# Kernel optimization log

Hardware: AMD Instinct MI355X
Metric: run time of the kernel (lower is better)

## Reference

```python
"""One inference step of a hybrid causal decoder trunk (YOCO-style dual path), DEPTH layers.

Layers 0..N_A-1 use a multi-scale causal pooling mixer. Layers N_A..DEPTH-1 use LongNet-style
dilated sliding-window attention with ALiBi. All of them read ONE shared K/V, computed once from
the residual stream after the last pooling layer (after its second half-step FFN).
Every layer is: half-step SwiGLU FFN, token mixer, half-step SwiGLU FFN. Each sub-layer is
wrapped by RMSNorm before and after (sandwich norm), and the post-norm output is added to the
residual with weight 1/2 (FFNs) or 1 (mixer).

Inputs:
  x_prompt   (BATCH, SEQ, D_MODEL)               new prompts, positions 0..SEQ-1
  x_sample   (DEC_BATCH, DEC_SEQ, D_MODEL)       new tokens, positions PAST_LEN..PAST_LEN+DEC_SEQ-1
  state_pool (N_A, DEC_BATCH, POOL_BUF, D_MODEL) last POOL_BUF pooling-input rows of each pooling layer
  cache_k, cache_v (DEC_BATCH, KV_BUF, N_HEADS, HEAD_DIM)
             last KV_BUF = min(MAX_WINDOW, PAST_LEN) rows of the shared K/V (contiguous window buffer)
  followed by the weights.
Output tuple:
  y_prompt (BATCH, SEQ, D_MODEL)
  y_sample (DEC_BATCH, DEC_SEQ, D_MODEL)
  new_state_pool_prompt (N_A, BATCH, POOL_BUF, D_MODEL)
  new_cache_k_prompt, new_cache_v_prompt (BATCH, min(MAX_WINDOW, SEQ), N_HEADS, HEAD_DIM)
  new_state_pool_sample (N_A, DEC_BATCH, POOL_BUF, D_MODEL)
  new_cache_k_sample, new_cache_v_sample (DEC_BATCH, KV_BUF, N_HEADS, HEAD_DIM)
"""
import jax, jax.numpy as jnp
from jax import lax

D_MODEL = 1024
BATCH = 8
SEQ = 2048
DEPTH = 4
DEC_BATCH = 32
DEC_SEQ = 8
PAST_LEN = 8192

N_A = DEPTH // 2
N_B = DEPTH - N_A
POOL_WINDOWS = (2, 4, 8, 16)
N_POOL_GROUPS = len(POOL_WINDOWS)
POOL_GROUP_DIM = D_MODEL // N_POOL_GROUPS
POOL_BUF = max(POOL_WINDOWS) - 1
HEAD_DIM = 64
N_HEADS = D_MODEL // HEAD_DIM
DIL_GROUPS = ((128, 1), (512, 4), (2048, 16))
N_DIL = len(DIL_GROUPS)
MAX_WINDOW = max(w for w, _ in DIL_GROUPS)
BAND = max(w // d for w, d in DIL_GROUPS)
D_FF = 2816
RMS_EPS = 1e-6
NEG_INF = -1e30
ATTN_SCALE = HEAD_DIM ** -0.5


def alibi_slopes(n):
    return 2.0 ** (-8.0 * jnp.arange(1, n + 1, dtype=jnp.float32) / n)


def rmsnorm(x, g):
    xf = x.astype(jnp.float32)
    y = xf * lax.rsqrt(jnp.mean(xf * xf, axis=-1, keepdims=True) + RMS_EPS)
    return (y * g.astype(jnp.float32)).astype(x.dtype)


def swiglu(x, w_gate, w_up, w_down):
    return (jax.nn.silu(x @ w_gate) * (x @ w_up)) @ w_down


def causal_multiscale_pool(u, prev, pos0):
    b, s, _ = u.shape
    n_prev = prev.shape[1]
    ext = jnp.concatenate([prev, u], axis=1).astype(jnp.float32)
    csum = jnp.pad(jnp.cumsum(ext, axis=1), ((0, 0), (1, 0), (0, 0)))
    end = n_prev + jnp.arange(s) + 1
    pos = pos0 + jnp.arange(s)
    groups = []
    for gi, win in enumerate(POOL_WINDOWS):
        ch = slice(gi * POOL_GROUP_DIM, (gi + 1) * POOL_GROUP_DIM)
        tot = csum[:, end, ch] - csum[:, jnp.maximum(end - win, 0), ch]
        cnt = jnp.minimum(pos + 1, win).astype(jnp.float32)
        groups.append(tot / cnt[None, :, None])
    pooled = jnp.stack(groups, axis=2)
    return pooled - u.astype(jnp.float32).reshape(b, s, N_POOL_GROUPS, POOL_GROUP_DIM)


def pool_mixer(hn, prev, pos0, w_in, w_grp, scale, w_out):
    b, s, d = hn.shape
    u = hn @ w_in
    z = causal_multiscale_pool(u, prev, pos0).astype(hn.dtype)
    z = jnp.einsum('bsgc,gcd->bsgd', z, w_grp).reshape(b, s, d)
    y = (z * scale) @ w_out
    rows = jnp.concatenate([prev, u], axis=1)[:, -POOL_BUF:]
    return y, rows


def softmax_stats(s):
    m = jnp.max(s, axis=-1, keepdims=True)
    p = jnp.exp(s - m)
    l = jnp.sum(p, axis=-1, keepdims=True)
    return p / l, (m + jnp.log(l))[..., 0]


def dilated_band_attn(q, k, v, dil, n_steps, slopes):
    b, s, h, dh = q.shape
    blk = dil * BAND
    sp = -(-s // blk) * blk
    n = sp // dil
    nb = n // BAND

    def split(t):
        t = jnp.pad(t, ((0, 0), (0, sp - s), (0, 0), (0, 0)))
        t = t.reshape(b, n, dil, h, dh).transpose(0, 2, 1, 3, 4)
        return t.reshape(b, dil, nb, BAND, h, dh)

    def with_prev(t):
        prev = jnp.pad(t, ((0, 0), (0, 0), (1, 0), (0, 0), (0, 0), (0, 0)))[:, :, :-1]
        return jnp.concatenate([prev, t], axis=3)

    qb = split(q)
    kk = with_prev(split(k))
    vv = with_prev(split(v))
    sc = jnp.einsum('brnqhe,brnkhe->brnhqk', qb, kk).astype(jnp.float32) * ATTN_SCALE
    qi = jnp.arange(BAND)[:, None]
    ki = jnp.arange(2 * BAND)[None, :]
    step = qi + BAND - ki
    kstep = jnp.arange(nb)[:, None, None] * BAND + ki[None] - BAND
    valid = (step >= 0)[None] & (step <= n_steps)[None] & (kstep >= 0)
    bias = -slopes[:, None, None] * (step * dil).astype(jnp.float32)[None]
    sc = jnp.where(valid[:, None], sc + bias, NEG_INF)
    p, lse = softmax_stats(sc)
    o = jnp.einsum('brnhqk,brnkhe->brnqhe', p.astype(v.dtype), vv)
    o = o.reshape(b, dil, n, h, dh).transpose(0, 2, 1, 3, 4).reshape(b, sp, h, dh)[:, :s]
    lse = lse.transpose(0, 1, 2, 4, 3).reshape(b, dil, n, h).transpose(0, 2, 1, 3).reshape(b, sp, h)[:, :s]
    return o, lse


def dilated_gather_attn(q, k_all, v_all, n_past, dil, n_steps, slopes):
    t = q.shape[1]
    dist = jnp.arange(n_steps + 1) * dil
    idx = n_past + jnp.arange(t)[:, None] - dist[None, :]
    valid = idx >= 0
    idx = jnp.maximum(idx, 0)
    kg = k_all[:, idx]
    vg = v_all[:, idx]
    sc = jnp.einsum('bthe,btkhe->bhtk', q, kg).astype(jnp.float32) * ATTN_SCALE
    sc = sc - slopes[:, None, None] * dist.astype(jnp.float32)[None, None, :]
    sc = jnp.where(valid[None, None], sc, NEG_INF)
    p, lse = softmax_stats(sc)
    o = jnp.einsum('bhtk,btkhe->bthe', p.astype(v_all.dtype), vg)
    return o, lse.transpose(0, 2, 1)


def dilated_mixer(hn, w_q, w_o, k_all, v_all, n_past, banded, slopes):
    b, s, d = hn.shape
    q = (hn @ w_q).reshape(b, s, N_DIL, N_HEADS, HEAD_DIM)
    outs, lses = [], []
    for gi, (win, dil) in enumerate(DIL_GROUPS):
        if banded:
            o, lse = dilated_band_attn(q[:, :, gi], k_all, v_all, dil, win // dil, slopes)
        else:
            o, lse = dilated_gather_attn(q[:, :, gi], k_all, v_all, n_past, dil, win // dil, slopes)
        outs.append(o)
        lses.append(lse)
    wts = jax.nn.softmax(jnp.stack(lses), axis=0)
    o = jnp.sum(wts[..., None] * jnp.stack(outs).astype(jnp.float32), axis=0)
    return o.reshape(b, s, d).astype(hn.dtype) @ w_o


def trunk(x, pool_prev, k_past, v_past, pos0, norm_g, ffn_w_gate, ffn_w_up, ffn_w_down,
          pool_w_in, pool_w_grp, pool_scale, pool_w_out, kv_norm, w_k, w_v, attn_w_q, attn_w_o):
    b, s, _ = x.shape
    slopes = alibi_slopes(N_HEADS)
    banded = k_past is None
    h = x
    pool_rows = []
    k_all = v_all = None
    n_past = 0
    buf = 0
    for layer in range(DEPTH):
        if layer == N_A:
            kvn = rmsnorm(h, kv_norm)
            k_new = (kvn @ w_k).reshape(b, s, N_HEADS, HEAD_DIM)
            v_new = (kvn @ w_v).reshape(b, s, N_HEADS, HEAD_DIM)
            if banded:
                k_all, v_all = k_new, v_new
                buf = min(MAX_WINDOW, s)
            else:
                n_past = k_past.shape[1]
                k_all = jnp.concatenate([k_past, k_new], axis=1)
                v_all = jnp.concatenate([v_past, v_new], axis=1)
                buf = n_past
        g = norm_g[layer]
        f = swiglu(rmsnorm(h, g[0]), ffn_w_gate[layer, 0], ffn_w_up[layer, 0], ffn_w_down[layer, 0])
        h = h + 0.5 * rmsnorm(f, g[1])
        hn = rmsnorm(h, g[2])
        if layer < N_A:
            y, rows = pool_mixer(hn, pool_prev[layer], pos0, pool_w_in[layer], pool_w_grp[layer],
                                 pool_scale[layer], pool_w_out[layer])
            pool_rows.append(rows)
        else:
            j = layer - N_A
            y = dilated_mixer(hn, attn_w_q[j], attn_w_o[j], k_all, v_all, n_past, banded, slopes)
        h = h + rmsnorm(y, g[3])
        f = swiglu(rmsnorm(h, g[4]), ffn_w_gate[layer, 1], ffn_w_up[layer, 1], ffn_w_down[layer, 1])
        h = h + 0.5 * rmsnorm(f, g[5])
    return h, jnp.stack(pool_rows), k_all[:, -buf:], v_all[:, -buf:]


def setup_inputs(seed: int = 0) -> dict:
    key = jax.random.key(seed)
    ks = jax.random.split(key, 20)
    nrm = jax.random.normal
    kv_buf = min(MAX_WINDOW, PAST_LEN)
    d, f, c = D_MODEL, D_FF, POOL_GROUP_DIM
    return {
        'x_prompt': nrm(ks[0], (BATCH, SEQ, d), jnp.float32),
        'x_sample': nrm(ks[1], (DEC_BATCH, DEC_SEQ, d), jnp.float32),
        'state_pool': nrm(ks[2], (N_A, DEC_BATCH, POOL_BUF, d), jnp.float32),
        'cache_k': nrm(ks[3], (DEC_BATCH, kv_buf, N_HEADS, HEAD_DIM), jnp.float32),
        'cache_v': nrm(ks[4], (DEC_BATCH, kv_buf, N_HEADS, HEAD_DIM), jnp.float32),
        'norm_g': 1.0 + 0.05 * nrm(ks[5], (DEPTH, 6, d), jnp.float32),
        'ffn_w_gate': nrm(ks[6], (DEPTH, 2, d, f), jnp.float32) * d ** -0.5,
        'ffn_w_up': nrm(ks[7], (DEPTH, 2, d, f), jnp.float32) * d ** -0.5,
        'ffn_w_down': nrm(ks[8], (DEPTH, 2, f, d), jnp.float32) * f ** -0.5,
        'pool_w_in': nrm(ks[9], (N_A, d, d), jnp.float32) * d ** -0.5,
        'pool_w_grp': nrm(ks[10], (N_A, N_POOL_GROUPS, c, c), jnp.float32) * c ** -0.5,
        'pool_scale': 1.0 + 0.1 * nrm(ks[11], (N_A, d), jnp.float32),
        'pool_w_out': nrm(ks[12], (N_A, d, d), jnp.float32) * d ** -0.5,
        'kv_norm': 1.0 + 0.05 * nrm(ks[13], (d,), jnp.float32),
        'w_k': nrm(ks[14], (d, d), jnp.float32) * d ** -0.5,
        'w_v': nrm(ks[15], (d, d), jnp.float32) * d ** -0.5,
        'attn_w_q': nrm(ks[16], (N_B, d, N_DIL * d), jnp.float32) * d ** -0.5,
        'attn_w_o': nrm(ks[17], (N_B, d, d), jnp.float32) * d ** -0.5,
    }


def reference(x_prompt, x_sample, state_pool, cache_k, cache_v, norm_g, ffn_w_gate, ffn_w_up,
              ffn_w_down, pool_w_in, pool_w_grp, pool_scale, pool_w_out, kv_norm, w_k, w_v,
              attn_w_q, attn_w_o):
    empty_pool = jnp.zeros((N_A, x_prompt.shape[0], 0, D_MODEL), x_prompt.dtype)
    y_prompt, pool_p, k_p, v_p = trunk(
        x_prompt, empty_pool, None, None, 0, norm_g, ffn_w_gate, ffn_w_up, ffn_w_down,
        pool_w_in, pool_w_grp, pool_scale, pool_w_out, kv_norm, w_k, w_v, attn_w_q, attn_w_o)
    y_sample, pool_s, k_s, v_s = trunk(
        x_sample, state_pool, cache_k, cache_v, PAST_LEN, norm_g, ffn_w_gate, ffn_w_up, ffn_w_down,
        pool_w_in, pool_w_grp, pool_scale, pool_w_out, kv_norm, w_k, w_v, attn_w_q, attn_w_o)
    return (y_prompt, y_sample, pool_p, k_p, v_p, pool_s, k_s, v_s)
```

## Files before the change

kernel.hip:

```cpp
#include <hip/hip_runtime.h>
#include <hip/hip_cooperative_groups.h>
#include <cstdio>
#include <cstdint>
namespace cg = cooperative_groups;

#ifndef REP_GEMM
#define REP_GEMM 1
#endif
#ifndef REP_ATTN
#define REP_ATTN 1
#endif
#ifndef REP_PRO
#define REP_PRO 1
#endif
#ifndef PROBE_SLOT
#define PROBE_SLOT -1
#endif
#ifndef PROBE_LMIN
#define PROBE_LMIN 0
#endif
#ifndef PROBE_LMAX
#define PROBE_LMAX 3
#endif
#ifndef PROBE_AMODE
// ... 54 lines not shown
struct Unit { const char* A; const char* B; int nt, pm, pn, ks; };

struct Sched {
    const char* A; const char* Bt; int ld, nN, nwgP, G, c, nsplit, ntf;
    __device__ __forceinline__ void init(const bf16_t* A_, const bf16_t* Bt_, int N, int K, int nsplit_, int G_, int c_) {
        A = (const char*)A_; Bt = (const char*)Bt_; ld = K; nN = N / BM; nwgP = 64 * nN; G = G_; c = c_; nsplit = nsplit_; ntf = K / BK; }
    int sfirst = 0;
    __device__ __forceinline__ bool next(int i, Unit& u) const {
        long L = (long)i * G + c; const size_t tstep = (size_t)BM * ld * 2;
        if (sfirst) { const bool hasS = c < nN * nsplit; if (i > (hasS ? 1 : 0)) return false; L = (hasS && i == 0) ? (long)nwgP + c : (long)c; }
        if (L < nwgP) {
            int wgid = (int)L; { const int q = nwgP / 8, xcd = wgid % 8, off = wgid / 8; wgid = xcd * q + off; }
            const int nig = 8 * nN, gid = wgid / nig, fm = gid * 8;
            u.pm = fm + ((wgid % nig) % 8); u.pn = (wgid % nig) / 8; u.ks = 0; u.nt = ntf;
            u.A = A + (size_t)u.pm * tstep; u.B = Bt + (size_t)u.pn * tstep; return true;
        }
        L -= nwgP; if (L >= (long)nN * nsplit) return false;
        u.pm = 64; u.pn = (int)(L % nN); u.ks = (int)(L / nN); u.nt = ntf / nsplit;
        const size_t koff = (size_t)u.ks * u.nt * (BK * 2);
        u.A = A + 64 * tstep + koff; u.B = Bt + (size_t)u.pn * tstep + koff; return true;
    }
};

__device__ __forceinline__ float silu_mul(float g, float u) { return g * u * __builtin_amdgcn_rcpf(1.0f + __expf(-g)); }

struct EpiSwiglu {
    static constexpr bool PERM = true, AFTER_DRAIN = false;
    bf16_t* O; const float* R;
    __device__ __forceinline__ void operator()(const f32x4 (&acc)[2][2][4][2], const Unit& u, int wr, int wc, int fr, int fq) const {
        asm volatile("" : "+v"(fr), "+v"(fq));
        const int col0 = u.pn * HALF + wc * 32 + 8 * fq;
#pragma unroll
        for (int ai = 0; ai < 2; ++ai)
#pragma unroll
            for (int m = 0; m < 4; ++m) {
                const int grow = u.pm * BM + ai * HALF + wr * 64 + m * 16 + fr; const float rs = R[grow];
                bf16_t* rowp = O + (size_t)grow * FF + col0;
                const f32x4 g0 = acc[ai][0][m][0] * rs, g1 = acc[ai][0][m][1] * rs, u0 = acc[ai][1][m][0] * rs, u1 = acc[ai][1][m][1] * rs;
                u32x4 w;
                w.x = pk2(silu_mul(g0[0], u0[0]), silu_mul(g0[1], u0[1])); w.y = pk2(silu_mul(g0[2], u0[2]), silu_mul(g0[3], u0[3]));
                w.z = pk2(silu_mul(g1[0], u1[0]), silu_mul(g1[1], u1[1])); w.w = pk2(silu_mul(g1[2], u1[2]), silu_mul(g1[3], u1[3]));
                *(u32x4*)rowp = w;
            }
    }
};
struct EpiQ {
    static constexpr bool PERM = true, AFTER_DRAIN = false;
    bf16_t* O; float scale; const float* R;
    __device__ __forceinline__ void operator()(const f32x4 (&acc)[2][2][4][2], const Unit& u, int wr, int wc, int fr, int fq) const {
        asm volatile("" : "+v"(fr), "+v"(fq));
        const int col0 = u.pn * BM + wc * 32 + 8 * fq;
#pragma unroll
        for (int ai = 0; ai < 2; ++ai)
#pragma unroll
            for (int m = 0; m < 4; ++m) {
                const int grow = u.pm * BM + ai * HALF + wr * 64 + m * 16 + fr; const float rs = scale * R[grow];
                bf16_t* rowp = O + (size_t)grow * NQ + col0;
#pragma unroll
                for (int bj = 0; bj < 2; ++bj) { const f32x4 v0 = acc[ai][bj][m][0] * rs, v1 = acc[ai][bj][m][1] * rs;
                    u32x4 w; w.x = pk2(v0[0], v0[1]); w.y = pk2(v0[2], v0[3]); w.z = pk2(v1[0], v1[1]); w.w = pk2(v1[2], v1[3]);
                    *(u32x4*)(rowp + bj * HALF) = w; }
            }
    }
};
struct EpiF32 {
    static constexpr bool PERM = false, AFTER_DRAIN = false;
    float* F; float* P; const float* R;
    __device__ __forceinline__ void operator()(const f32x4 (&acc)[2][2][4][2], const Unit& u, int wr, int wc, int fr, int fq) const {
        asm volatile("" : "+v"(fr), "+v"(fq));
        float* base = (u.pm < 64) ? F + (size_t)u.pm * BM * D : P + (size_t)u.ks * BM * D;
        const int col0 = u.pn * BM + wc * 32 + 4 * fq;
#pragma unroll
        for (int ai = 0; ai < 2; ++ai)
#pragma unroll
            for (int m = 0; m < 4; ++m) {
                const int lrow = ai * HALF + wr * 64 + m * 16 + fr; const float rs = R ? R[u.pm * BM + lrow] : 1.0f;
                float* rowp = base + (size_t)lrow * D + col0;
#pragma unroll
                for (int bj = 0; bj < 2; ++bj)
#pragma unroll
                    for (int n = 0; n < 2; ++n) *(f32x4*)(rowp + bj * HALF + n * 16) = acc[ai][bj][m][n] * rs;
                asm volatile("" ::: "memory");
            }
    }
};
struct EpiU {
    static constexpr bool PERM = false, AFTER_DRAIN = false;
    bf16_t* U; float* P; const float* R; float* po;
    __device__ __forceinline__ void operator()(const f32x4 (&acc)[2][2][4][2], const Unit& u, int wr, int wc, int fr, int fq) const {
        asm volatile("" : "+v"(fr), "+v"(fq));
        const int col0 = u.pn * BM + wc * 32 + 4 * fq;
#pragma unroll
        for (int ai = 0; ai < 2; ++ai)
#pragma unroll
            for (int m = 0; m < 4; ++m) {
                const int lrow = ai * HALF + wr * 64 + m * 16 + fr, grow = u.pm * BM + lrow; const float rs = R[grow];
                if (u.pm < 64) {
                    bf16_t* rowp = U + (size_t)grow * D + col0; const int t = grow & (SEQ - 1);
                    float* sp = (t >= SEQ - 15) ? po + ((size_t)(grow >> 11) * 15 + (t - (SEQ - 15))) * D + col0 : nullptr;
#pragma unroll
                    for (int bj = 0; bj < 2; ++bj)
#pragma unroll
                        for (int n = 0; n < 2; ++n) { const f32x4 v = acc[ai][bj][m][n] * rs; u32x2 w; w.x = pk2(v[0], v[1]); w.y = pk2(v[2], v[3]); *(u32x2*)(rowp + bj * HALF + n * 16) = w;
                            if (sp) *(f32x4*)(sp + bj * HALF + n * 16) = v; }
                } else {
                    float* rowp = P + (size_t)u.ks * BM * D + (size_t)lrow * D + col0;
#pragma unroll
                    for (int bj = 0; bj < 2; ++bj)
#pragma unroll
                        for (int n = 0; n < 2; ++n) *(f32x4*)(rowp + bj * HALF + n * 16) = acc[ai][bj][m][n] * rs;
                }
                asm volatile("" ::: "memory");
            }
    }
};
struct EpiKV {
    static constexpr bool PERM = false, AFTER_DRAIN = false;
    float *oKp, *oVp, *oKs, *oVs; bf16_t *KB, *VB, *KBS, *VBS; const float* R;
    __device__ __forceinline__ void operator()(const f32x4 (&acc)[2][2][4][2], const Unit& u, int wr, int wc, int fr, int fq) const {
        asm volatile("" : "+v"(fr), "+v"(fq));
        const bool isV = u.pn >= 4; const int col0 = (u.pn & 3) * BM + wc * 32 + 4 * fq;
#pragma unroll
        for (int ai = 0; ai < 2; ++ai)
#pragma unroll
            for (int m = 0; m < 4; ++m) {
                const int lrow = ai * HALF + wr * 64 + m * 16 + fr; float* fo; bf16_t* bo; const float rs = R[u.pm * BM + lrow];
                if (u.pm < 64) { const size_t g = (size_t)(u.pm * BM + lrow) * D; fo = (isV ? oVp : oKp) + g; bo = (isV ? VB : KB) + g; }
                else { const int b = lrow >> 3, t = lrow & 7; fo = (isV ? oVs : oKs) + ((size_t)b * KVB + (KVB - DT) + t) * D; bo = (isV ? VBS : KBS) + ((size_t)b * SROWS + KVB + t) * D; }
#pragma unroll
                for (int bj = 0; bj < 2; ++bj)
#pragma unroll
                    for (int n = 0; n < 2; ++n) { const f32x4 v = acc[ai][bj][m][n] * rs; const int c = col0 + bj * HALF + n * 16;
                        *(f32x4*)(fo + c) = v; u32x2 w; w.x = pk2(v[0], v[1]); w.y = pk2(v[2], v[3]); *(u32x2*)(bo + c) = w; }
                asm volatile("" ::: "memory");
            }
    }
};

template <class Epi>
__device__ __forceinline__ void gemm_phase(LAS unsigned char* lds, const Sched& S, const Epi& E, int tid) {
    const int wid = __builtin_amdgcn_readfirstlane(tid >> 6), lane = tid & 63, wr = wid >> 2, wc = wid & 3, fr = lane & 15, fq = lane >> 4;
    const int ld = S.ld;
    unsigned voffA[2], voffB[2];
#pragma unroll
    for (int i = 0; i < 2; ++i) { int R, C; stage_rc(tid * 16 + i * 8192, R, C); const int Rb = Epi::PERM ? ((R & ~31) + perm32(R & 31)) : R;
        voffA[i] = (unsigned)(R * ld + C) * 2u; voffB[i] = (unsigned)(Rb * ld + C) * 2u; }
    const size_t kstep = (size_t)(BK * 2);
    const size_t hstep = (size_t)HALF * ld * 2;
    const unsigned ldsw = (unsigned)wid * 1024u;
// ... 100 lines not shown
                if (fq == 0) P[(ai * 128 + wr * 64 + m * 16 + fr) * 4 + wc] = sq; }
        asm volatile("s_waitcnt lgkmcnt(0)" ::: "memory"); __builtin_amdgcn_s_barrier(); asm volatile("" ::: "memory");
        const int row = wid * 32 + (lane & 31);
        if (lane < 32) { const float t = (P[row * 4 + 0] + P[row * 4 + 1]) + (P[row * 4 + 2] + P[row * 4 + 3]);
            __hip_atomic_store(xbuf + (size_t)(u.pm * 256 + row) * 4 + u.pn, __float_as_uint(t), __ATOMIC_RELAXED, __HIP_MEMORY_SCOPE_AGENT); }
        asm volatile("s_waitcnt vmcnt(0)" ::: "memory");
        if (lane == 0) __hip_atomic_fetch_add(cnt + 64 * u.pm, 1u, __ATOMIC_RELAXED, __HIP_MEMORY_SCOPE_AGENT);
        if (wid == 0) {
            unsigned sp = 0;
            while ((unsigned)__builtin_amdgcn_readfirstlane(__hip_atomic_load(cnt + 64 * u.pm, __ATOMIC_RELAXED, __HIP_MEMORY_SCOPE_AGENT)) < want) { __builtin_amdgcn_s_sleep(2); if (++sp > (1u << 22)) break; }
            __builtin_amdgcn_fence(__ATOMIC_ACQUIRE, "agent");
        }
        asm volatile("s_waitcnt vmcnt(0) lgkmcnt(0)" ::: "memory"); __builtin_amdgcn_s_barrier(); asm volatile("" ::: "memory");
        if (lane < 32) { const unsigned* sl = xbuf + (size_t)(u.pm * 256 + row) * 4; float t = 0.f;
#pragma unroll
            for (int q = 0; q < 4; ++q) t += __uint_as_float(__hip_atomic_load(sl + q, __ATOMIC_RELAXED, __HIP_MEMORY_SCOPE_AGENT));
            S[row] = t; }
        asm volatile("s_waitcnt lgkmcnt(0)" ::: "memory"); __builtin_amdgcn_s_barrier(); asm volatile("" ::: "memory");
    }
};
struct EpiNorm {
    static constexpr bool PERM = false, AFTER_DRAIN = true;
    float* P; bf16_t* H; const float* gpost; float alpha; const float* gnext; bf16_t* XN; const float* gkv; bf16_t* XN2; float* yout;
    PanelEx e1, e2; LAS unsigned char* xl; int tid; float* R;
    __device__ __forceinline__ void operator()(f32x4 (&acc)[2][2][4][2], const pg8::Unit& u, int wr, int wc, int fr, int fq) const {
        asm volatile("" : "+v"(fr), "+v"(fq));
        const int col0 = u.pn * 256 + wc * 32 + 4 * fq;
        if (u.pm >= 64) {
            float* base = P + (size_t)u.ks * 256 * D;
#pragma unroll
            for (int ai = 0; ai < 2; ++ai)
#pragma unroll
                for (int m = 0; m < 4; ++m) { float* rowp = base + (size_t)(ai * 128 + wr * 64 + m * 16 + fr) * D + col0;
#pragma unroll
                    for (int bj = 0; bj < 2; ++bj)
#pragma unroll
                        for (int n = 0; n < 2; ++n) *(f32x4*)(rowp + bj * 128 + n * 16) = acc[ai][bj][m][n];
                    asm volatile("" ::: "memory"); }
            return;
        }
    }
    __device__ __forceinline__ void fused(f32x4 (&acc)[2][2][4][2], const pg8::Unit& u, int wr, int wc, int fr, int fq) const {
        asm volatile("" : "+v"(fr), "+v"(fq));
        const int col0 = u.pn * 256 + wc * 32 + 4 * fq;
        int lane = tid & 63; asm volatile("" : "+v"(lane));
        const int wid = wr * 4 + wc;
        const LAS float* S = (const LAS float*)(xl + 4096);
// ... 14 lines not shown
            for (int bj = 0; bj < 2; ++bj)
#pragma unroll
                for (int n = 0; n < 2; ++n) hraw[m][bj][n] = *(const u32x2*)(hp + bj * 128 + n * 16); }
        e1.run(part, u, wr, wc, fr, fq, xl, wid, lane);
        {
            f32x4 g[2][2];
#pragma unroll
            for (int bj = 0; bj < 2; ++bj)
#pragma unroll
                for (int n = 0; n < 2; ++n) g[bj][n] = *(const f32x4*)(gpost + col0 + bj * 128 + n * 16);
#pragma unroll
            for (int ai = 0; ai < 2; ++ai)
#pragma unroll
                for (int m = 0; m < 4; ++m) { const int r = ai * 128 + wr * 64 + m * 16 + fr; const float rf = alpha * __builtin_amdgcn_rsqf(S[r] * (1.0f / D) + EPS);
                    float sq = 0.f;
#pragma unroll
                    for (int bj = 0; bj < 2; ++bj)
#pragma unroll
                        for (int n = 0; n < 2; ++n) { const u32x2 hw = (ai == 0) ? hraw[m][bj][n] : *(const u32x2*)(H + (size_t)(u.pm * 256 + r) * D + col0 + bj * 128 + n * 16); const f32x4 ho = (f32x4){bf_lo(hw.x), bf_hi(hw.x), bf_lo(hw.y), bf_hi(hw.y)}; const f32x4 hn = ho + acc[ai][bj][m][n] * rf * g[bj][n]; acc[ai][bj][m][n] = hn; sq += ss4(hn); }
                    part[ai][m] = sq;
                    asm volatile("" : "+v"(acc[ai][0][m][0]), "+v"(acc[ai][0][m][1]), "+v"(acc[ai][1][m][0]), "+v"(acc[ai][1][m][1]), "+v"(part[ai][m]));
                    if (m & 1) asm volatile("" ::: "memory"); }
        }
        e2.run(part, u, wr, wc, fr, fq, xl, wid, lane);
        {
#pragma unroll
            for (int ai = 0; ai < 2; ++ai)
#pragma unroll
                for (int m = 0; m < 4; ++m) { const int r = ai * 128 + wr * 64 + m * 16 + fr;
                    const size_t off = (size_t)(u.pm * 256 + r) * D + col0;
                    if (u.pn == 0 && wc == 0 && fq == 0) R[u.pm * 256 + r] = __builtin_amdgcn_rsqf(S[r] * (1.0f / D) + EPS);
#pragma unroll
                    for (int bj = 0; bj < 2; ++bj)
#pragma unroll
                        for (int n = 0; n < 2; ++n) { const f32x4 hn = acc[ai][bj][m][n];
                            if (yout) *(f32x4*)(yout + O_YP + off + bj * 128 + n * 16) = hn; else st_bf4(H + off + bj * 128 + n * 16, hn); }
                    asm volatile("" ::: "memory"); }
        }
    }
};

struct TrJob { const float* W; bf16_t* WT; const float* gain; int K, N, mode, item; };
struct TrSrc { const float *w_gate, *w_up, *w_down, *p_win, *w_k, *w_v, *a_wo, *a_wq, *norm_g, *kv_norm; unsigned char* ws; };
constexpr int TR_I_FFN = 24 * 1408, TR_I_SQ = 6 * 512, TR_I_Q = 2 * 1536, TR_NITEMS = TR_I_FFN + TR_I_SQ + TR_I_Q;
__device__ __forceinline__ void tr_decode(const TrSrc& T, int it, TrJob& j) {
    int r = it;
    if (r < TR_I_FFN) { const int job = r / 1408, li = job / 3, kind = job % 3; j.item = r % 1408;
        bf16_t* dst = (bf16_t*)(T.ws + WS_FFN + (size_t)li * FFN_STRIDE);
        const float* gpre = T.norm_g + (size_t)((li >> 1) * 6 + ((li & 1) ? 4 : 0)) * D;
        if (kind == 0) { j.W = T.w_gate + (size_t)li * D * FF; j.K = D; j.N = FF; j.WT = dst; j.mode = 1; j.gain = gpre; }
        else if (kind == 1) { j.W = T.w_up + (size_t)li * D * FF; j.K = D; j.N = FF; j.WT = dst; j.mode = 2; j.gain = gpre; }
        else { j.W = T.w_down + (size_t)li * D * FF; j.K = FF; j.N = D; j.WT = (bf16_t*)((unsigned char*)dst + WD_OFF); j.mode = 0; j.gain = nullptr; }
        return; }
    r -= TR_I_FFN;
// ... 61 lines not shown
                    for (int j = 0; j < 4; ++j) f[k][j] += (t[0][j] + t[1][j]) + (t[2][j] + t[3][j]);
                }
                for (; s < nsplit; ++s) {
#pragma unroll
                    for (int j = 0; j < 4; ++j) f[k][j] += *(const f32x4*)(p + (size_t)s * MS * D + 256 * j);
                }
            }
#pragma unroll
            for (int j = 0; j < 4; ++j) h[k][j] = ld_bf4(H + ro[k] + 256 * j);
        }
        f32x4 g[4];
#pragma unroll
        for (int j = 0; j < 4; ++j) g[j] = *(const f32x4*)(gpost + 4 * lane + 256 * j);
#pragma unroll
        for (int k = 0; k < NR; ++k) {
            float ss = 0.f;
#pragma unroll
            for (int j = 0; j < 4; ++j) ss += ss4(f[k][j]);
            const float rf = alpha * __builtin_amdgcn_rsqf(wave_sum(ss, lane) * (1.0f / D) + EPS);
#pragma unroll
            for (int j = 0; j < 4; ++j) h[k][j] += f[k][j] * rf * g[j];
        }
    }
    float rh[NR];
#pragma unroll
    for (int k = 0; k < NR; ++k) {
        float ss = 0.f;
#pragma unroll
        for (int j = 0; j < 4; ++j) ss += ss4(h[k][j]);
        rh[k] = __builtin_amdgcn_rsqf(wave_sum(ss, lane) * (1.0f / D) + EPS);
    }
    if (yout) {
#pragma unroll
        for (int k = 0; k < NR; ++k) { const int m = m0 + k * stride; float* yo = (m < MP) ? yout + O_YP + ro[k] : yout + O_YS + (ro[k] - (size_t)MP * D);
#pragma unroll
            for (int j = 0; j < 4; ++j) *(f32x4*)(yo + 256 * j) = h[k][j]; }
    } else {
#pragma unroll
        for (int k = 0; k < NR; ++k) {
#pragma unroll
            for (int j = 0; j < 4; ++j) st_bf4(H + ro[k] + 256 * j, h[k][j]);
            if (lane == 0) R[m0 + k * stride] = rh[k];
        }
    }
}
__device__ __forceinline__ void norm_pass(const Ctx& C0, int mode, const float* xp, const float* xs, const float* Fb, const float* Pb, int nsplit, const float* gpost, float alpha,
                                          bf16_t* H, const float* gnext, bf16_t* XN, const float* gkv, bf16_t* XN2, float* yout, float* R, int m_lo = 0) {
    Ctx C = C0; asm volatile("" : "+v"(C.lane));
    int m = m_lo + C.gw;
    for (; m + 3 * C.NGW < M; m += 4 * C.NGW) norm_rows<4>(C.lane, m, C.NGW, mode, xp, xs, Fb, Pb, nsplit, gpost, alpha, H, gnext, XN, gkv, XN2, yout, R);
    for (; m < M; m += C.NGW) norm_rows<1>(C.lane, m, C.NGW, mode, xp, xs, Fb, Pb, nsplit, gpost, alpha, H, gnext, XN, gkv, XN2, yout, R);
}

template <int NS>
__device__ __forceinline__ void norm_sample_wg(int tid_, int wave, int row, LAS float* red, const float* Pb, const float* gpost, float alpha, bf16_t* H, const float* gnext, bf16_t* XN,
                                               const float* gkv, bf16_t* XN2, float* yout, float* R) {
    int tid = tid_; asm volatile("" : "+v"(tid));
    const int lane = tid & 63, c = 2 * tid;
    const float* p = Pb + (size_t)row * D + c;
    f32x2 pv[NS];
#pragma unroll
    for (int q = 0; q < NS; ++q) pv[q] = *(const f32x2*)(p + (size_t)q * MS * D);
    const size_t ro = (size_t)(MP + row) * D + c;
    const unsigned hw = *(const unsigned*)(H + ro);
    const f32x2 g1 = *(const f32x2*)(gpost + c);
    f32x2 f = pv[0];
#pragma unroll
    for (int q = 1; q < NS; ++q) f += pv[q];
    float ss = wave_sum(f.x * f.x + f.y * f.y, lane);
    if (lane == 0) red[wave] = ss;
    __syncthreads();
    float tot = 0.f;
#pragma unroll
    for (int q = 0; q < 8; ++q) tot += red[q];
    const float rf = alpha * __builtin_amdgcn_rsqf(tot * (1.0f / D) + EPS);
    const f32x2 h = (f32x2){bf_lo(hw), bf_hi(hw)} + f * rf * g1;
    ss = wave_sum(h.x * h.x + h.y * h.y, lane);
    if (lane == 0) red[8 + wave] = ss;
    __syncthreads();
    tot = 0.f;
#pragma unroll
    for (int q = 0; q < 8; ++q) tot += red[8 + q];
    const float rh = __builtin_amdgcn_rsqf(tot * (1.0f / D) + EPS);
    if (yout) { *(f32x2*)(yout + O_YS + (size_t)row * D + c) = h; }
    else { *(unsigned*)(H + ro) = pk2(h.x, h.y); if (tid == 0) R[MP + row] = rh; }
}

__device__ __forceinline__ void pool_pass(const Ctx& C0, int layer, const bf16_t* Ub, const float* Pb, int nsplit, const float* state, bf16_t* Z, float* out) {
    Ctx C = C0; asm volatile("" : "+v"(C.lane));
    const int NIT = NB * 64 * 4 + DB * 4;
    for (int it = C.gw; it < NIT; it += C.NGW) {
        if (it < NB * 64 * 4) {
            const int cgp = it & 3, chunk = (it >> 2) & 63, b = it >> 8, w = 2 << cgp, col = cgp * 256 + 4 * C.lane, t0 = chunk * 32;
            const bf16_t* U = Ub + (size_t)b * SEQ * D + col; bf16_t* Zb = Z + (size_t)b * SEQ * D + col;
            f32x4 s = {0.f, 0.f, 0.f, 0.f};
            {
                f32x4 pre[15];
#pragma unroll
                for (int j = 1; j < 16; ++j) { const int t = t0 - j; pre[j - 1] = ld_bf4(U + (size_t)((j < w && t >= 0) ? t : t0) * D); }
#pragma unroll
                for (int j = 1; j < 16; ++j) { const int t = t0 - j; s += pre[j - 1] * ((j < w && t >= 0) ? 1.0f : 0.0f); }
            }
            for (int tb = t0; tb < t0 + 32; tb += 8) {
                f32x4 ua[8], ub[8];
#pragma unroll
                for (int q = 0; q < 8; ++q) { const int t = tb + q, tp = t - w + 1; ua[q] = ld_bf4(U + (size_t)t * D); ub[q] = ld_bf4(U + (size_t)(tp >= 0 ? tp : 0) * D); }
#pragma unroll
                for (int q = 0; q < 8; ++q) { const int t = tb + q, tp = t - w + 1; const f32x4 ut = ua[q];
                    s += ut;
                    const float rc = 1.0f / (float)((t + 1 < w) ? (t + 1) : w);
                    const f32x4 z = s * rc - ut;
                    u32x2 o; o.x = pk2(z.x, z.y); o.y = pk2(z.z, z.w); *(u32x2*)(Zb + (size_t)t * D) = o;
                    if (tp >= 0) s -= ub[q]; }
            }
        } else {
            const int r = it - NB * 64 * 4, cgp = r & 3, b = r >> 2, w = 2 << cgp, col = cgp * 256 + 4 * C.lane;
            f32x4 ext[23];
            const float* st = state + ((size_t)(layer * DB + b) * 15) * D + col;
#pragma unroll
            for (int e = 0; e < 15; ++e) ext[e] = *(const f32x4*)(st + (size_t)e * D);
#pragma unroll
            for (int t = 0; t < 8; ++t) {
                const float* p = Pb + (size_t)(b * 8 + t) * D + col; f32x4 pa[8];
#pragma unroll
                for (int s = 0; s < 8; ++s) pa[s] = *(const f32x4*)(p + (size_t)s * MS * D);
                ext[15 + t] = ((pa[0] + pa[1]) + (pa[2] + pa[3])) + ((pa[4] + pa[5]) + (pa[6] + pa[7]));
            }
            bf16_t* Zb = Z + ((size_t)MP + b * 8) * D + col; float* po = out + O_PS + ((size_t)(layer * DB + b) * 15) * D + col;
            const float rc = 1.0f / (float)w;
#pragma unroll
            for (int t = 0; t < 8; ++t) {
                f32x4 s = {0.f, 0.f, 0.f, 0.f};
#pragma unroll
                for (int j = 0; j < 16; ++j) if (j < w) s += ext[15 + t - j];
                const f32x4 z = s * rc - ext[15 + t];
                u32x2 o; o.x = pk2(z.x, z.y); o.y = pk2(z.z, z.w); *(u32x2*)(Zb + (size_t)t * D) = o;
// ... 339 lines not shown
                float* dst = out + (kv ? O_VS : O_KS) + ((size_t)b * KVB + (j - DT)) * D + 4 * C.lane;
                bf16_t* bd = (kv ? VBS : KBS) + ((size_t)b * SROWS + j) * D + 4 * C.lane;
#pragma unroll
                for (int q = 0; q < 4; ++q) { const f32x4 v = __builtin_nontemporal_load((const f32x4*)(src + 256 * q));
                    if (!wincopy && j >= DT) __builtin_nontemporal_store(v, (f32x4*)(dst + 256 * q));
                    if (need) { u32x2 w; w.x = pk2(v.x, v.y); w.y = pk2(v.z, v.w); *(u32x2*)(bd + 256 * q) = w; } }
            }
            norm_pass(C, 0, x_p, x_s, nullptr, nullptr, 1, nullptr, 0.f, H, norm_g, XN, nullptr, nullptr, nullptr, Rs);
        } else {
            const int l = (ph - 1) / SLOTS, slot = (ph - 1) % SLOTS;
            const bool pool = l < 2; const int j = l - 2;
            const float* gl = norm_g + (size_t)l * 6 * D;
            int gt = -1; const bf16_t* gA = nullptr; const bf16_t* gB = nullptr; int gN = 0, gK = 0, gS = 1; const float* gR = nullptr;
            const bool fuse = MK_ONE_LAUNCH && (C.G == 256);
            const float* np_gpost = nullptr; const float* np_gnext = nullptr; const float* np_gkv = nullptr; float np_alpha = 0.f; float* np_yout = nullptr; int fp = 0;
            switch (slot) {
                case 0: if (l == 2) { gt = 3; gA = H; gB = (const bf16_t*)(ws + WS_WKV); gN = 2 * D; gK = D; } else did = false; break;
                case 1: case 9: { const int li = l * 2 + (slot == 9); gt = 0; gA = H; gB = (const bf16_t*)(ws + WS_FFN + (size_t)li * FFN_STRIDE); gN = 2 * FF; gK = D; } break;
                case 2: case 10: { const int li = l * 2 + (slot == 10); gt = fuse ? 4 : 1; gA = ACT; gB = (const bf16_t*)(ws + WS_FFN + (size_t)li * FFN_STRIDE + WD_OFF); gN = D; gK = FF; gS = 22;
                    if (slot == 2) { np_gpost = gl + D; np_alpha = 0.5f; np_gnext = gl + 2 * D; fp = l * 3; }
                    else { np_gpost = gl + 5 * D; np_alpha = 0.5f; np_gnext = (l < 3) ? gl + 6 * D : gl; np_gkv = (l == 1) ? kv_norm : nullptr; np_yout = (l == 3) ? out : nullptr; fp = l * 3 + 2; } } break;
                case 3: if (fuse) norm_sample_wg<22>(tid_, C.wave, bx_, (LAS float*)(lds + XL_OFF), Pb, gl + D, 0.5f, H, gl + 2 * D, XN, nullptr, nullptr, nullptr, Rs);
                        else norm_pass(C, 1, nullptr, nullptr, Fb, Pb, 22, gl + D, 0.5f, H, gl + 2 * D, XN, nullptr, nullptr, nullptr, Rs, 0); break;
                case 4: if (pool) { gt = 5; gA = H; gB = (const bf16_t*)(ws + WS_WIN) + (size_t)l * D * D; gN = D; gK = D; gS = 8; }
                        else { gt = 2; gA = H; gB = (const bf16_t*)(ws + WS_WQ) + (size_t)j * NQ * D; gN = NQ; gK = D; } break;
                case 5: if (pool) pool_pass(C, l, (const bf16_t*)Fb, Pb, 8, state, XN2, out); else for (int rep_ = 0; rep_ < REP_ATTN; ++rep_) attn_phase(C, again_ ? PROBE_AMODE : 3, bx_, lds, ACT, KB, VB, KBS, VBS, OG, LSE); break;
                case 6: if (!pool) combine_pass(C, OG, LSE, XN2); else did = false; break;
                case 7: gt = fuse ? 4 : 1; np_gpost = gl + 3 * D; np_alpha = 1.0f; np_gnext = gl + 4 * D; fp = l * 3 + 1; gA = XN2; gB = pool ? (const bf16_t*)(ws + WS_WEFF) + (size_t)l * D * D : (const bf16_t*)(ws + WS_WO) + (size_t)j * D * D; gN = D; gK = D; gS = 8; break;
                case 8: if (fuse) norm_sample_wg<8>(tid_, C.wave, bx_, (LAS float*)(lds + XL_OFF), Pb, gl + 3 * D, 1.0f, H, gl + 4 * D, XN, nullptr, nullptr, nullptr, Rs);
                        else norm_pass(C, 1, nullptr, nullptr, Fb, Pb, 8, gl + 3 * D, 1.0f, H, gl + 4 * D, XN, nullptr, nullptr, nullptr, Rs, 0); break;
                case 11: if (fuse) norm_sample_wg<22>(tid_, C.wave, bx_, (LAS float*)(lds + XL_OFF), Pb, gl + 5 * D, 0.5f, H, (l < 3) ? gl + 6 * D : gl, XN, (l == 1) ? kv_norm : nullptr, XN2, (l == 3) ? out : nullptr, Rs);
                         else norm_pass(C, 1, nullptr, nullptr, Fb, Pb, 22, gl + 5 * D, 0.5f, H, (l < 3) ? gl + 6 * D : gl, XN, (l == 1) ? kv_norm : nullptr, XN2, (l == 3) ? out : nullptr, Rs, 0); break;
                default: break;
            }
            if (gt >= 0) for (int rep_ = 0; rep_ < REP_GEMM; ++rep_) {
                pg8::Sched S; S.init(gA, gB, gN, gK, gS, C.G, bx_); S.sfirst = (gt == 4) ? 1 : 0;
                if (gt == 0) { pg8::EpiSwiglu E{ACT, Rs}; pg8::gemm_phase(lds, S, E, tid_); }
                else if (gt == 1) { pg8::EpiF32 E{Fb, Pb, gR}; pg8::gemm_phase(lds, S, E, tid_); }
                else if (gt == 5) { pg8::EpiU E{(bf16_t*)Fb, Pb, Rs, out + O_PP + (size_t)l * NB * 15 * D}; pg8::gemm_phase(lds, S, E, tid_); }
                else if (gt == 2) { pg8::EpiQ E{ACT, 0.125f * 1.4426950408889634f, Rs}; pg8::gemm_phase(lds, S, E, tid_); }
                else if (gt == 4) {
                    unsigned* cntw = (unsigned*)(ws + WS_CNT);
                    PanelEx e1{(unsigned*)(ws + WS_X1), cntw, 32u * (unsigned)(2 * fp + 1)}, e2{(unsigned*)(ws + WS_X2), cntw, 32u * (unsigned)(2 * fp + 2)};
                    EpiNorm E{Pb, H, np_gpost, np_alpha, np_gnext, XN, np_gkv, XN2, np_yout, e1, e2, lds + XL_OFF, tid_, Rs}; pg8::gemm_phase(lds, S, E, tid_); }
                else { pg8::EpiKV E{out + O_KP, out + O_VP, out + O_KS, out + O_VS, KB, VB, KBS, VBS, Rs}; pg8::gemm_phase(lds, S, E, tid_); }
                if (C.G == 256 && !again_) {
                    int c0 = -1, lo = 0, cnt = 0;
                    if (slot == 1 || slot == 9) { c0 = 150; cnt = CP_Q_UG; lo = (l * 2 + (slot == 9)) * CP_Q_UG; }
                    else if (slot == 4 && !pool) { c0 = 12; cnt = CP_Q_WQ; lo = 8 * CP_Q_UG + j * CP_Q_WQ; }
                    else if (slot == 0) { c0 = 8; cnt = CP_Q_KV; lo = 8 * CP_Q_UG + 2 * CP_Q_WQ; }
                    if (c0 >= 0 && bx_ >= c0) copy_rows(C.lane, (bx_ - c0) * NWAVES + C.wave, (256 - c0) * NWAVES, lo, cnt, cache_k, cache_v, out);
                }
            }
        }
#if MK_ONE_LAUNCH
        if (did && ph + 1 < args.ph_hi) { if (ph == 0) grid.sync(); else xcd_barrier(xbar); }
        if (PROBE_SLOT >= 0 && ph > 0 && (ph - 1) % SLOTS == PROBE_SLOT && (ph - 1) / SLOTS >= PROBE_LMIN && (ph - 1) / SLOTS <= PROBE_LMAX && !again_) { again_ = 1; --ph; } else again_ = 0;
#endif
    }
}

extern "C" void kernel_launch(void* const* d_in, const int* in_sizes, int n_in, void* d_out, int out_size, void* d_ws, size_t ws_size, hipStream_t stream) {
    static int grid = 0;
    if (grid == 0) {
        if (n_in != 18 || ws_size < WS_END) { fprintf(stderr, "kernel_launch: unexpected inputs (n_in %d, ws %zu < %zu)\n", n_in, ws_size, (size_t)WS_END); grid = -1; return; }
        int dev = 0, cus = 0;
        if (hipGetDevice(&dev) != hipSuccess || hipDeviceGetAttribute(&cus, hipDeviceAttributeMultiprocessorCount, dev) != hipSuccess) { grid = -1; return; }
// ... 27 lines not shown
```

Before: 3.965 ms.

## Defer RMSNorm row-scale reduction to consumers, removing second cross-panel exchange

The fused norm epilogue no longer runs a second cross-workgroup panel exchange to finish the sum of squares. Each column panel writes its partial sum into a 4-wide per-row slot, and every downstream GEMM epilogue sums the four partials and applies rsqrt itself. The pooling input GEMM now writes fp32 through the generic epilogue instead of a dedicated bf16+state epilogue, and pool_pass reads fp32 and writes the state rows itself. This removes one inter-workgroup synchronization per fused norm, at the cost of extra row-scale loads in epilogues and doubled bytes for the pooling activation.

Result: no change. 3.959 ms (-0.2%).

```diff
diff --git a/kernel.hip b/kernel.hip
--- a/kernel.hip
+++ b/kernel.hip
@@ -100,6 +100,7 @@
     }
 };
 
+__device__ __forceinline__ float row_scale(const float* R, int row) { const f32x4 q = *(const f32x4*)(R + 4 * (size_t)row); return __builtin_amdgcn_rsqf(((q.x + q.y) + (q.z + q.w)) * (1.0f / 1024.0f) + 1e-6f); }
 __device__ __forceinline__ float silu_mul(float g, float u) { return g * u * __builtin_amdgcn_rcpf(1.0f + __expf(-g)); }
 
 struct EpiSwiglu {
@@ -112,7 +113,7 @@
         for (int ai = 0; ai < 2; ++ai)
 #pragma unroll
             for (int m = 0; m < 4; ++m) {
-                const int grow = u.pm * BM + ai * HALF + wr * 64 + m * 16 + fr; const float rs = R[grow];
+                const int grow = u.pm * BM + ai * HALF + wr * 64 + m * 16 + fr; const float rs = row_scale(R, grow);
                 bf16_t* rowp = O + (size_t)grow * FF + col0;
                 const f32x4 g0 = acc[ai][0][m][0] * rs, g1 = acc[ai][0][m][1] * rs, u0 = acc[ai][1][m][0] * rs, u1 = acc[ai][1][m][1] * rs;
                 u32x4 w;
@@ -132,7 +133,7 @@
         for (int ai = 0; ai < 2; ++ai)
 #pragma unroll
             for (int m = 0; m < 4; ++m) {
-                const int grow = u.pm * BM + ai * HALF + wr * 64 + m * 16 + fr; const float rs = scale * R[grow];
+                const int grow = u.pm * BM + ai * HALF + wr * 64 + m * 16 + fr; const float rs = scale * row_scale(R, grow);
                 bf16_t* rowp = O + (size_t)grow * NQ + col0;
 #pragma unroll
                 for (int bj = 0; bj < 2; ++bj) { const f32x4 v0 = acc[ai][bj][m][0] * rs, v1 = acc[ai][bj][m][1] * rs;
@@ -152,42 +153,12 @@
         for (int ai = 0; ai < 2; ++ai)
 #pragma unroll
             for (int m = 0; m < 4; ++m) {
-                const int lrow = ai * HALF + wr * 64 + m * 16 + fr; const float rs = R ? R[u.pm * BM + lrow] : 1.0f;
+                const int lrow = ai * HALF + wr * 64 + m * 16 + fr; const float rs = R ? row_scale(R, u.pm * BM + lrow) : 1.0f;
                 float* rowp = base + (size_t)lrow * D + col0;
 #pragma unroll
                 for (int bj = 0; bj < 2; ++bj)
 #pragma unroll
                     for (int n = 0; n < 2; ++n) *(f32x4*)(rowp + bj * HALF + n * 16) = acc[ai][bj][m][n] * rs;
-                asm volatile("" ::: "memory");
-            }
-    }
-};
-struct EpiU {
-    static constexpr bool PERM = false, AFTER_DRAIN = false;
-    bf16_t* U; float* P; const float* R; float* po;
-    __device__ __forceinline__ void operator()(const f32x4 (&acc)[2][2][4][2], const Unit& u, int wr, int wc, int fr, int fq) const {
-        asm volatile("" : "+v"(fr), "+v"(fq));
-        const int col0 = u.pn * BM + wc * 32 + 4 * fq;
-#pragma unroll
-        for (int ai = 0; ai < 2; ++ai)
-#pragma unroll
-            for (int m = 0; m < 4; ++m) {
-                const int lrow = ai * HALF + wr * 64 + m * 16 + fr, grow = u.pm * BM + lrow; const float rs = R[grow];
-                if (u.pm < 64) {
-                    bf16_t* rowp = U + (size_t)grow * D + col0; const int t = grow & (SEQ - 1);
-                    float* sp = (t >= SEQ - 15) ? po + ((size_t)(grow >> 11) * 15 + (t - (SEQ - 15))) * D + col0 : nullptr;
-#pragma unroll
-                    for (int bj = 0; bj < 2; ++bj)
-#pragma unroll
-                        for (int n = 0; n < 2; ++n) { const f32x4 v = acc[ai][bj][m][n] * rs; u32x2 w; w.x = pk2(v[0], v[1]); w.y = pk2(v[2], v[3]); *(u32x2*)(rowp + bj * HALF + n * 16) = w;
-                            if (sp) *(f32x4*)(sp + bj * HALF + n * 16) = v; }
-                } else {
-                    float* rowp = P + (size_t)u.ks * BM * D + (size_t)lrow * D + col0;
-#pragma unroll
-                    for (int bj = 0; bj < 2; ++bj)
-#pragma unroll
-                        for (int n = 0; n < 2; ++n) *(f32x4*)(rowp + bj * HALF + n * 16) = acc[ai][bj][m][n] * rs;
-                }
                 asm volatile("" ::: "memory");
             }
     }
@@ -202,7 +173,7 @@
         for (int ai = 0; ai < 2; ++ai)
 #pragma unroll
             for (int m = 0; m < 4; ++m) {
-                const int lrow = ai * HALF + wr * 64 + m * 16 + fr; float* fo; bf16_t* bo; const float rs = R[u.pm * BM + lrow];
+                const int lrow = ai * HALF + wr * 64 + m * 16 + fr; float* fo; bf16_t* bo; const float rs = row_scale(R, u.pm * BM + lrow);
                 if (u.pm < 64) { const size_t g = (size_t)(u.pm * BM + lrow) * D; fo = (isV ? oVp : oKp) + g; bo = (isV ? VB : KB) + g; }
                 else { const int b = lrow >> 3, t = lrow & 7; fo = (isV ? oVs : oKs) + ((size_t)b * KVB + (KVB - DT) + t) * D; bo = (isV ? VBS : KBS) + ((size_t)b * SROWS + KVB + t) * D; }
 #pragma unroll
@@ -349,7 +320,7 @@
 struct EpiNorm {
     static constexpr bool PERM = false, AFTER_DRAIN = true;
     float* P; bf16_t* H; const float* gpost; float alpha; const float* gnext; bf16_t* XN; const float* gkv; bf16_t* XN2; float* yout;
-    PanelEx e1, e2; LAS unsigned char* xl; int tid; float* R;
+    PanelEx e1; LAS unsigned char* xl; int tid; float* R;
     __device__ __forceinline__ void operator()(f32x4 (&acc)[2][2][4][2], const pg8::Unit& u, int wr, int wc, int fr, int fq) const {
         asm volatile("" : "+v"(fr), "+v"(fq));
         const int col0 = u.pn * 256 + wc * 32 + 4 * fq;
@@ -410,14 +381,23 @@
                     asm volatile("" : "+v"(acc[ai][0][m][0]), "+v"(acc[ai][0][m][1]), "+v"(acc[ai][1][m][0]), "+v"(acc[ai][1][m][1]), "+v"(part[ai][m]));
                     if (m & 1) asm volatile("" ::: "memory"); }
         }
-        e2.run(part, u, wr, wc, fr, fq, xl, wid, lane);
+        {
+            LAS float* P = (LAS float*)xl;
+#pragma unroll
+            for (int ai = 0; ai < 2; ++ai)
+#pragma unroll
+                for (int m = 0; m < 4; ++m) { float sq = part[ai][m]; sq += lane_xor(sq, lane, 16); sq += lane_xor(sq, lane, 32);
+                    if (fq == 0) P[(ai * 128 + wr * 64 + m * 16 + fr) * 4 + wc] = sq; }
+            asm volatile("s_waitcnt lgkmcnt(0)" ::: "memory"); __builtin_amdgcn_s_barrier(); asm volatile("" ::: "memory");
+            const int row = wid * 32 + (lane & 31);
+            if (lane < 32 && !yout) R[(size_t)(u.pm * 256 + row) * 4 + u.pn] = (P[row * 4 + 0] + P[row * 4 + 1]) + (P[row * 4 + 2] + P[row * 4 + 3]);
+        }
         {
 #pragma unroll
             for (int ai = 0; ai < 2; ++ai)
 #pragma unroll
                 for (int m = 0; m < 4; ++m) { const int r = ai * 128 + wr * 64 + m * 16 + fr;
                     const size_t off = (size_t)(u.pm * 256 + r) * D + col0;
-                    if (u.pn == 0 && wc == 0 && fq == 0) R[u.pm * 256 + r] = __builtin_amdgcn_rsqf(S[r] * (1.0f / D) + EPS);
 #pragma unroll
                     for (int bj = 0; bj < 2; ++bj)
 #pragma unroll
@@ -525,13 +505,13 @@
             for (int j = 0; j < 4; ++j) h[k][j] += f[k][j] * rf * g[j];
         }
     }
-    float rh[NR];
+    float sq[NR];
 #pragma unroll
     for (int k = 0; k < NR; ++k) {
         float ss = 0.f;
 #pragma unroll
         for (int j = 0; j < 4; ++j) ss += ss4(h[k][j]);
-        rh[k] = __builtin_amdgcn_rsqf(wave_sum(ss, lane) * (1.0f / D) + EPS);
+        sq[k] = wave_sum(ss, lane);
     }
     if (yout) {
 #pragma unroll
@@ -543,7 +523,7 @@
         for (int k = 0; k < NR; ++k) {
 #pragma unroll
             for (int j = 0; j < 4; ++j) st_bf4(H + ro[k] + 256 * j, h[k][j]);
-            if (lane == 0) R[m0 + k * stride] = rh[k];
+            if (lane == 0) *(f32x4*)(R + 4 * (size_t)(m0 + k * stride)) = (f32x4){sq[k], 0.f, 0.f, 0.f};
         }
     }
 }
@@ -584,37 +564,32 @@
     tot = 0.f;
 #pragma unroll
     for (int q = 0; q < 8; ++q) tot += red[8 + q];
-    const float rh = __builtin_amdgcn_rsqf(tot * (1.0f / D) + EPS);
     if (yout) { *(f32x2*)(yout + O_YS + (size_t)row * D + c) = h; }
-    else { *(unsigned*)(H + ro) = pk2(h.x, h.y); if (tid == 0) R[MP + row] = rh; }
-}
-
-__device__ __forceinline__ void pool_pass(const Ctx& C0, int layer, const bf16_t* Ub, const float* Pb, int nsplit, const float* state, bf16_t* Z, float* out) {
+    else { *(unsigned*)(H + ro) = pk2(h.x, h.y); if (tid == 0) *(f32x4*)(R + 4 * (size_t)(MP + row)) = (f32x4){tot, 0.f, 0.f, 0.f}; }
+}
+
+__device__ __forceinline__ void pool_pass(const Ctx& C0, int layer, const float* Fb, const float* Pb, int nsplit, const float* state, bf16_t* Z, float* out) {
     Ctx C = C0; asm volatile("" : "+v"(C.lane));
     const int NIT = NB * 64 * 4 + DB * 4;
     for (int it = C.gw; it < NIT; it += C.NGW) {
         if (it < NB * 64 * 4) {
             const int cgp = it & 3, chunk = (it >> 2) & 63, b = it >> 8, w = 2 << cgp, col = cgp * 256 + 4 * C.lane, t0 = chunk * 32;
-            const bf16_t* U = Ub + (size_t)b * SEQ * D + col; bf16_t* Zb = Z + (size_t)b * SEQ * D + col;
+            const float* U = Fb + (size_t)b * SEQ * D + col; bf16_t* Zb = Z + (size_t)b * SEQ * D + col;
+            float* po = out + O_PP + ((size_t)(layer * NB + b) * 15) * D + col;
             f32x4 s = {0.f, 0.f, 0.f, 0.f};
-            {
-                f32x4 pre[15];
-#pragma unroll
-                for (int j = 1; j < 16; ++j) { const int t = t0 - j; pre[j - 1] = ld_bf4(U + (size_t)((j < w && t >= 0) ? t : t0) * D); }
-#pragma unroll
-                for (int j = 1; j < 16; ++j) { const int t = t0 - j; s += pre[j - 1] * ((j < w && t >= 0) ? 1.0f : 0.0f); }
-            }
+            for (int j = 1; j < w; ++j) { const int t = t0 - j; if (t >= 0) s += *(const f32x4*)(U + (size_t)t * D); }
             for (int tb = t0; tb < t0 + 32; tb += 8) {
                 f32x4 ua[8], ub[8];
 #pragma unroll
-                for (int q = 0; q < 8; ++q) { const int t = tb + q, tp = t - w + 1; ua[q] = ld_bf4(U + (size_t)t * D); ub[q] = ld_bf4(U + (size_t)(tp >= 0 ? tp : 0) * D); }
+                for (int q = 0; q < 8; ++q) { const int t = tb + q, tp = t - w + 1; ua[q] = *(const f32x4*)(U + (size_t)t * D); ub[q] = *(const f32x4*)(U + (size_t)(tp >= 0 ? tp : 0) * D); }
 #pragma unroll
                 for (int q = 0; q < 8; ++q) { const int t = tb + q, tp = t - w + 1; const f32x4 ut = ua[q];
                     s += ut;
                     const float rc = 1.0f / (float)((t + 1 < w) ? (t + 1) : w);
                     const f32x4 z = s * rc - ut;
                     u32x2 o; o.x = pk2(z.x, z.y); o.y = pk2(z.z, z.w); *(u32x2*)(Zb + (size_t)t * D) = o;
-                    if (tp >= 0) s -= ub[q]; }
+                    if (tp >= 0) s -= ub[q];
+                    if (t >= SEQ - 15) *(f32x4*)(po + (size_t)(t - (SEQ - 15)) * D) = ut; }
             }
         } else {
             const int r = it - NB * 64 * 4, cgp = r & 3, b = r >> 2, w = 2 << cgp, col = cgp * 256 + 4 * C.lane;
@@ -1000,9 +975,9 @@
                     else { np_gpost = gl + 5 * D; np_alpha = 0.5f; np_gnext = (l < 3) ? gl + 6 * D : gl; np_gkv = (l == 1) ? kv_norm : nullptr; np_yout = (l == 3) ? out : nullptr; fp = l * 3 + 2; } } break;
                 case 3: if (fuse) norm_sample_wg<22>(tid_, C.wave, bx_, (LAS float*)(lds + XL_OFF), Pb, gl + D, 0.5f, H, gl + 2 * D, XN, nullptr, nullptr, nullptr, Rs);
                         else norm_pass(C, 1, nullptr, nullptr, Fb, Pb, 22, gl + D, 0.5f, H, gl + 2 * D, XN, nullptr, nullptr, nullptr, Rs, 0); break;
-                case 4: if (pool) { gt = 5; gA = H; gB = (const bf16_t*)(ws + WS_WIN) + (size_t)l * D * D; gN = D; gK = D; gS = 8; }
+                case 4: if (pool) { gt = 1; gR = Rs; gA = H; gB = (const bf16_t*)(ws + WS_WIN) + (size_t)l * D * D; gN = D; gK = D; gS = 8; }
                         else { gt = 2; gA = H; gB = (const bf16_t*)(ws + WS_WQ) + (size_t)j * NQ * D; gN = NQ; gK = D; } break;
-                case 5: if (pool) pool_pass(C, l, (const bf16_t*)Fb, Pb, 8, state, XN2, out); else for (int rep_ = 0; rep_ < REP_ATTN; ++rep_) attn_phase(C, again_ ? PROBE_AMODE : 3, bx_, lds, ACT, KB, VB, KBS, VBS, OG, LSE); break;
+                case 5: if (pool) pool_pass(C, l, Fb, Pb, 8, state, XN2, out); else for (int rep_ = 0; rep_ < REP_ATTN; ++rep_) attn_phase(C, again_ ? PROBE_AMODE : 3, bx_, lds, ACT, KB, VB, KBS, VBS, OG, LSE); break;
                 case 6: if (!pool) combine_pass(C, OG, LSE, XN2); else did = false; break;
                 case 7: gt = fuse ? 4 : 1; np_gpost = gl + 3 * D; np_alpha = 1.0f; np_gnext = gl + 4 * D; fp = l * 3 + 1; gA = XN2; gB = pool ? (const bf16_t*)(ws + WS_WEFF) + (size_t)l * D * D : (const bf16_t*)(ws + WS_WO) + (size_t)j * D * D; gN = D; gK = D; gS = 8; break;
                 case 8: if (fuse) norm_sample_wg<8>(tid_, C.wave, bx_, (LAS float*)(lds + XL_OFF), Pb, gl + 3 * D, 1.0f, H, gl + 4 * D, XN, nullptr, nullptr, nullptr, Rs);
@@ -1015,12 +990,11 @@
                 pg8::Sched S; S.init(gA, gB, gN, gK, gS, C.G, bx_); S.sfirst = (gt == 4) ? 1 : 0;
                 if (gt == 0) { pg8::EpiSwiglu E{ACT, Rs}; pg8::gemm_phase(lds, S, E, tid_); }
                 else if (gt == 1) { pg8::EpiF32 E{Fb, Pb, gR}; pg8::gemm_phase(lds, S, E, tid_); }
-                else if (gt == 5) { pg8::EpiU E{(bf16_t*)Fb, Pb, Rs, out + O_PP + (size_t)l * NB * 15 * D}; pg8::gemm_phase(lds, S, E, tid_); }
                 else if (gt == 2) { pg8::EpiQ E{ACT, 0.125f * 1.4426950408889634f, Rs}; pg8::gemm_phase(lds, S, E, tid_); }
                 else if (gt == 4) {
                     unsigned* cntw = (unsigned*)(ws + WS_CNT);
-                    PanelEx e1{(unsigned*)(ws + WS_X1), cntw, 32u * (unsigned)(2 * fp + 1)}, e2{(unsigned*)(ws + WS_X2), cntw, 32u * (unsigned)(2 * fp + 2)};
-                    EpiNorm E{Pb, H, np_gpost, np_alpha, np_gnext, XN, np_gkv, XN2, np_yout, e1, e2, lds + XL_OFF, tid_, Rs}; pg8::gemm_phase(lds, S, E, tid_); }
+                    PanelEx e1{(unsigned*)(ws + WS_X1), cntw, 32u * (unsigned)(fp + 1)};
+                    EpiNorm E{Pb, H, np_gpost, np_alpha, np_gnext, XN, np_gkv, XN2, np_yout, e1, lds + XL_OFF, tid_, Rs}; pg8::gemm_phase(lds, S, E, tid_); }
                 else { pg8::EpiKV E{out + O_KP, out + O_VP, out + O_KS, out + O_VS, KB, VB, KBS, VBS, Rs}; pg8::gemm_phase(lds, S, E, tid_); }
                 if (C.G == 256 && !again_) {
                     int c0 = -1, lo = 0, cnt = 0;
```
